# Kernel tuning notes

Measured on AMD Instinct MI355X. Metric: run time of the kernel, lower is better.

The kernel has to match this reference:

```python
"""Hybrid flow-matching backbone: DEPTH DeepNorm post-norm layers over an un-noised context prefix and a latent grid.

Each layer (same weights for context and latent tokens):
  adaLN-modulated stream -> one combined input projection whose columns are split between
    (A) bidirectional multi-scale retention (8 heads, chunkwise-recurrent form, 2D axial rotary on latent q/k,
        per-head GroupNorm, swish output gate), and
    (B) a Conformer convolution module (GLU -> centred depthwise conv width 31 -> LayerNorm -> swish),
  concatenated over head groups -> one output projection -> gated residual with DeepNorm alpha -> LayerNorm;
  then an adaLN-modulated squared-ReLU MLP -> gated residual with alpha -> LayerNorm.
Context tokens are modulated by c_ctx and only read context; latent retention scans start from the final
context state of the same direction; the convolution treats context and latent as separate sequences.

Inputs:  x (BATCH, SEQ, D_MODEL), c (BATCH, D_MODEL), ctx (BATCH, CTX_LEN, D_MODEL), c_ctx (D_MODEL,),
         per-layer weights stacked on a leading DEPTH axis.
Output:  latent stream (BATCH, SEQ, D_MODEL).
"""
import jax
import jax.numpy as jnp
from jax import lax

D_MODEL = 1024
BATCH = 2
SEQ = 16384
DEPTH = 4

GRID_W = 64
CTX_LEN = 256
RET_HEADS = 8
RET_DK = 64
RET_DV = 64
QK_WIDTH = RET_HEADS * RET_DK
RET_WIDTH = RET_HEADS * RET_DV
CONV_CH = 512
CONV_WIDTH = 31
MIX_WIDTH = RET_WIDTH + CONV_CH
D_FF = 4 * D_MODEL
CHUNK = 128
ROPE_BASE = 10000.0
LN_EPS = 1e-5
DEEPNORM_ALPHA = (2 * DEPTH) ** 0.25
DEEPNORM_BETA = (8 * DEPTH) ** -0.25
Q_OFF = 0
K_OFF = Q_OFF + QK_WIDTH
V_OFF = K_OFF + QK_WIDTH
G_OFF = V_OFF + RET_WIDTH
A_OFF = G_OFF + RET_WIDTH
B_OFF = A_OFF + CONV_CH
IN_WIDTH = B_OFF + CONV_CH


def layer_norm(x, w, b):
    xf = x.astype(jnp.float32)
    mu = jnp.mean(xf, axis=-1, keepdims=True)
    var = jnp.mean(jnp.square(xf - mu), axis=-1, keepdims=True)
    y = (xf - mu) * lax.rsqrt(var + LN_EPS)
    return (y * w.astype(jnp.float32) + b.astype(jnp.float32)).astype(x.dtype)


def modulate(h, shift, scale):
    return h * (1.0 + scale) + shift


def adaln(cond, w_ada, b_ada):
    return jnp.split(jax.nn.silu(cond) @ w_ada + b_ada, 6, axis=-1)


def rope_tables(n):
    rows = n // GRID_W
    row = jnp.repeat(jnp.arange(rows, dtype=jnp.float32), GRID_W)
    col = jnp.tile(jnp.arange(GRID_W, dtype=jnp.float32), rows)
    n_freq = RET_DK // 4
    inv = ROPE_BASE ** (-jnp.arange(n_freq, dtype=jnp.float32) / n_freq)
    ang = jnp.concatenate([row[:, None] * inv, col[:, None] * inv], axis=-1)
    return jnp.cos(ang), jnp.sin(ang)


def apply_rope(t, cos, sin):
    c = cos.astype(t.dtype)
    s = sin.astype(t.dtype)
    t1 = t[..., 0::2]
    t2 = t[..., 1::2]
    return jnp.stack([t1 * c - t2 * s, t1 * s + t2 * c], axis=-1).reshape(t.shape)


def split_heads(t, d):
    b, n, _ = t.shape
    return t.reshape(b, n, RET_HEADS, d).transpose(0, 2, 1, 3)


def flip_seq(t):
    return t[:, :, ::-1]


def retention_scan(q, k, v, log_gamma, s0):
    """Chunkwise-recurrent retention S_n = gamma S_{n-1} + k_n^T v_n, o_n = q_n S_n, starting from s0.
    q, k (B, H, N, dk); v (B, H, N, dv); log_gamma (H,) negative; s0 (B, H, dk, dv)."""
    b, h, n, _ = q.shape
    dv = v.shape[-1]
    nc = n // CHUNK
    lg = log_gamma.astype(jnp.float32)[:, None]
    idx = jnp.arange(CHUNK, dtype=jnp.float32)
    diff = idx[:, None] - idx[None, :]
    intra = jnp.where(diff >= 0, jnp.exp(lg[:, :, None] * jnp.maximum(diff, 0.0)), 0.0)
    q_dec = jnp.exp(lg * (idx + 1.0))
    k_dec = jnp.exp(lg * (CHUNK - 1.0 - idx))
    c_dec = jnp.exp(lg * CHUNK)

    def chunks(t):
        return t.astype(jnp.float32).reshape(b, h, nc, CHUNK, t.shape[-1]).transpose(2, 0, 1, 3, 4)

    def step(s, qkv):
        qc, kc, vc = qkv
        scores = jnp.einsum('bhid,bhjd->bhij', qc, kc) * intra
        o = (jnp.einsum('bhij,bhjv->bhiv', scores, vc)
             + jnp.einsum('bhid,bhdv->bhiv', qc * q_dec[..., None], s))
        s = s * c_dec[..., None] + jnp.einsum('bhjd,bhjv->bhdv', kc * k_dec[..., None], vc)
        return s, o

    s_fin, o = lax.scan(step, s0.astype(jnp.float32), (chunks(q), chunks(k), chunks(v)))
    return o.transpose(1, 2, 0, 3, 4).reshape(b, h, n, dv), s_fin


def final_state(k, v, log_gamma):
    length = k.shape[2]
    lg = log_gamma.astype(jnp.float32)[:, None]
    w = jnp.exp(lg * (length - 1.0 - jnp.arange(length, dtype=jnp.float32)))
    return jnp.einsum('bhjd,bhjv->bhdv', k.astype(jnp.float32) * w[..., None], v.astype(jnp.float32))


def retention_readout(o, g, gn_w, gn_b):
    mu = jnp.mean(o, axis=-1, keepdims=True)
    var = jnp.mean(jnp.square(o - mu), axis=-1, keepdims=True)
    on = (o - mu) * lax.rsqrt(var + LN_EPS)
    b, h, n, dv = on.shape
    on = on.transpose(0, 2, 1, 3).reshape(b, n, h * dv)
    on = (on * gn_w.astype(jnp.float32) + gn_b.astype(jnp.float32)).astype(g.dtype)
    return jax.nn.silu(g) * on


def conformer_conv(a, gate, conv_w, conv_b, ln_w, ln_b):
    u = a * jax.nn.sigmoid(gate)
    u = lax.conv_general_dilated(
        u, conv_w[:, None, :], window_strides=(1,),
        padding=[(CONV_WIDTH // 2, CONV_WIDTH // 2)],
        dimension_numbers=('NWC', 'WIO', 'NWC'),
        feature_group_count=CONV_CH) + conv_b
    return jax.nn.silu(layer_norm(u, ln_w, ln_b))


def mixer_output(o_ret, p, gn_w, gn_b, conv_w, conv_b, cln_w, cln_b, w_out):
    ret = retention_readout(o_ret, p[..., G_OFF:A_OFF], gn_w, gn_b)
    conv = conformer_conv(p[..., A_OFF:B_OFF], p[..., B_OFF:IN_WIDTH], conv_w, conv_b, cln_w, cln_b)
    return jnp.concatenate([ret, conv], axis=-1) @ w_out


def mlp_sublayer(h, shift, scale, gate, w1, w2, ln_w, ln_b):
    y = jnp.square(jax.nn.relu(modulate(h, shift, scale) @ w1)) @ w2
    return layer_norm(DEEPNORM_ALPHA * h + gate * y, ln_w, ln_b)


def setup_inputs(seed: int = 0) -> dict:
    key = jax.random.key(seed)
    ks = jax.random.split(key, 22)
    f32 = jnp.float32

    def nrm(k, shape, s):
        return jax.random.normal(k, shape, f32) * s

    base_rate = jnp.log(-jnp.log1p(-(2.0 ** (-5.0 - jnp.arange(RET_HEADS, dtype=f32)))))
    v_scale = jnp.ones((IN_WIDTH,), f32).at[V_OFF:G_OFF].set(DEEPNORM_BETA)
    return {
        'x': nrm(ks[0], (BATCH, SEQ, D_MODEL), 1.0),
        'c': nrm(ks[1], (BATCH, D_MODEL), 1.0),
        'ctx': nrm(ks[2], (BATCH, CTX_LEN, D_MODEL), 1.0),
        'c_ctx': nrm(ks[3], (D_MODEL,), 1.0),
        'w_ada': nrm(ks[4], (DEPTH, D_MODEL, 6 * D_MODEL), 0.5 * D_MODEL ** -0.5),
        'b_ada': nrm(ks[5], (DEPTH, 6 * D_MODEL), 0.01),
        'w_in': nrm(ks[6], (DEPTH, D_MODEL, IN_WIDTH), D_MODEL ** -0.5) * v_scale,
        'ret_log_rate_fwd': base_rate + nrm(ks[7], (DEPTH, RET_HEADS), 0.1),
        'ret_log_rate_bwd': base_rate + nrm(ks[8], (DEPTH, RET_HEADS), 0.1),
        'ret_gn_w': 1.0 + nrm(ks[9], (DEPTH, RET_WIDTH), 0.02),
        'ret_gn_b': nrm(ks[10], (DEPTH, RET_WIDTH), 0.02),
        'conv_w': nrm(ks[11], (DEPTH, CONV_WIDTH, CONV_CH), CONV_WIDTH ** -0.5),
        'conv_b': nrm(ks[12], (DEPTH, CONV_CH), 0.02),
        'conv_ln_w': 1.0 + nrm(ks[13], (DEPTH, CONV_CH), 0.02),
        'conv_ln_b': nrm(ks[14], (DEPTH, CONV_CH), 0.02),
        'w_out': nrm(ks[15], (DEPTH, MIX_WIDTH, D_MODEL), DEEPNORM_BETA * MIX_WIDTH ** -0.5),
        'ln1_w': 1.0 + nrm(ks[16], (DEPTH, D_MODEL), 0.02),
        'ln1_b': nrm(ks[17], (DEPTH, D_MODEL), 0.02),
        'w_ff1': nrm(ks[18], (DEPTH, D_MODEL, D_FF), D_MODEL ** -0.5),
        'w_ff2': nrm(ks[19], (DEPTH, D_FF, D_MODEL), DEEPNORM_BETA * D_FF ** -0.5),
        'ln2_w': 1.0 + nrm(ks[20], (DEPTH, D_MODEL), 0.02),
        'ln2_b': nrm(ks[21], (DEPTH, D_MODEL), 0.02),
    }


def reference(x, c, ctx, c_ctx, w_ada, b_ada, w_in, ret_log_rate_fwd, ret_log_rate_bwd,
              ret_gn_w, ret_gn_b, conv_w, conv_b, conv_ln_w, conv_ln_b, w_out,
              ln1_w, ln1_b, w_ff1, w_ff2, ln2_w, ln2_b):
    n = x.shape[1]
    cos, sin = rope_tables(n)
    zero_state = jnp.zeros((x.shape[0], RET_HEADS, RET_DK, RET_DV), jnp.float32)

    for l in range(DEPTH):
        last = l == DEPTH - 1
        sh1, sc1, g1, sh2, sc2, g2 = [t[:, None, :] for t in adaln(c, w_ada[l], b_ada[l])]
        csh1, csc1, cg1, csh2, csc2, cg2 = adaln(c_ctx, w_ada[l], b_ada[l])
        lg_f = -jnp.exp(ret_log_rate_fwd[l])
        lg_b = -jnp.exp(ret_log_rate_bwd[l])

        hc = modulate(ctx, csh1, csc1)
        if last:
            pkv = hc @ w_in[l][:, K_OFF:G_OFF]
            kc = split_heads(pkv[..., :QK_WIDTH], RET_DK)
            vc = split_heads(pkv[..., QK_WIDTH:], RET_DV)
            s_f = final_state(kc, vc, lg_f)
            s_b = final_state(flip_seq(kc), flip_seq(vc), lg_b)
        else:
            pc = hc @ w_in[l]
            qc = split_heads(pc[..., Q_OFF:K_OFF], RET_DK)
            kc = split_heads(pc[..., K_OFF:V_OFF], RET_DK) * (RET_DK ** -0.5)
            vc = split_heads(pc[..., V_OFF:G_OFF], RET_DV)
            oc_f, s_f = retention_scan(qc, kc, vc, lg_f, zero_state)
            oc_b, s_b = retention_scan(flip_seq(qc), flip_seq(kc), flip_seq(vc), lg_b, zero_state)
            mix_c = mixer_output(oc_f + flip_seq(oc_b), pc, ret_gn_w[l], ret_gn_b[l],
                                 conv_w[l], conv_b[l], conv_ln_w[l], conv_ln_b[l], w_out[l])

        p = modulate(x, sh1, sc1) @ w_in[l]
        q = apply_rope(split_heads(p[..., Q_OFF:K_OFF], RET_DK), cos, sin)
        k = apply_rope(split_heads(p[..., K_OFF:V_OFF], RET_DK), cos, sin) * (RET_DK ** -0.5)
        v = split_heads(p[..., V_OFF:G_OFF], RET_DV)
        o_f, _ = retention_scan(q, k, v, lg_f, s_f)
        o_b, _ = retention_scan(flip_seq(q), flip_seq(k), flip_seq(v), lg_b, s_b)
        mix_x = mixer_output(o_f + flip_seq(o_b), p, ret_gn_w[l], ret_gn_b[l],
                             conv_w[l], conv_b[l], conv_ln_w[l], conv_ln_b[l], w_out[l])
        x = layer_norm(DEEPNORM_ALPHA * x + g1 * mix_x, ln1_w[l], ln1_b[l])
        x = mlp_sublayer(x, sh2, sc2, g2, w_ff1[l], w_ff2[l], ln2_w[l], ln2_b[l])

        if not last:
            ctx = layer_norm(DEEPNORM_ALPHA * ctx + cg1 * mix_c, ln1_w[l], ln1_b[l])
            ctx = mlp_sublayer(ctx, csh2, csc2, cg2, w_ff1[l], w_ff2[l], ln2_w[l], ln2_b[l])

    return x
```

## Files before the change

### kernel.hip

```cpp
#include <hip/hip_runtime.h>
#include <hip/hip_cooperative_groups.h>
#include <cstdio>
namespace cg = cooperative_groups;

#define LAS __attribute__((address_space(3)))
typedef unsigned short bf16_t;
typedef short bf16x8 __attribute__((ext_vector_type(8)));
typedef float f32x4 __attribute__((ext_vector_type(4)));
typedef unsigned u32x4 __attribute__((ext_vector_type(4)));
typedef unsigned u32x2 __attribute__((ext_vector_type(2)));

constexpr int DM = 1024, NLAT = 32768, MTOT = 33280, SEQL = 16384, DEPTH = 4;
constexpr int INW = 3072, DFF = 4096, NRC = 260  ;
constexpr float LN_EPS = 1e-5f;
constexpr float ALPHA = 1.681792830507429f;
constexpr float LOG2E = 1.4426950408889634f;

constexpr size_t OFF_WIN = 0;
constexpr size_t OFF_WOUT = OFF_WIN + (size_t)INW * DM * 2;
constexpr size_t OFF_WFF1 = OFF_WOUT + (size_t)DM * DM * 2;
constexpr size_t OFF_WFF2 = OFF_WFF1 + (size_t)DFF * DM * 2;
constexpr size_t OFF_ADA = OFF_WFF2 + (size_t)DFF * DM * 2;
constexpr size_t OFF_ROPE = OFF_ADA + (size_t)DEPTH * 3 * 6144 * 4;
constexpr size_t OFF_X = OFF_ROPE + 256 * 16 * 8;
constexpr size_t OFF_H = OFF_X + (size_t)MTOT * DM * 4;
constexpr size_t OFF_R = OFF_H + (size_t)MTOT * DM * 2;
constexpr size_t R_QKVG = 0;
constexpr size_t R_U = R_QKVG + (size_t)MTOT * 2048 * 2;
constexpr size_t R_KV = R_U + (size_t)MTOT * 512 * 2;
constexpr size_t R_ST = R_KV + (size_t)2 * NRC * 8 * 4096 * 4;
constexpr size_t R_END = R_ST + (size_t)2 * NRC * 8 * 4096 * 2;
constexpr size_t HM_BYTES = (size_t)MTOT * DFF * 2;
constexpr size_t WS_END = OFF_R + (R_END > HM_BYTES ? R_END : HM_BYTES);
constexpr int LDS_BYTES = 131072;

struct Params {
    const float *x, *c, *ctx, *c_ctx, *w_ada, *b_ada, *w_in, *rate_f, *rate_b, *gn_w, *gn_b, *conv_w, *conv_b, *cln_w, *cln_b, *w_out,
        *ln1_w, *ln1_b, *w_ff1, *w_ff2, *ln2_w, *ln2_b;
    float* out;
    unsigned char* ws;
};

__device__ __forceinline__ unsigned f2bf(float f) { unsigned u = __builtin_bit_cast(unsigned, f); return (u + 0x7fffu + ((u >> 16) & 1u)) >> 16; }
__device__ __forceinline__ float bf2f(unsigned b) { return __builtin_bit_cast(float, b << 16); }
__device__ __forceinline__ float bflo(unsigned u) { return __builtin_bit_cast(float, u << 16); }
__device__ __forceinline__ float bfhi(unsigned u) { return __builtin_bit_cast(float, u & 0xffff0000u); }
__device__ __forceinline__ unsigned cvt_pk_bf16(float lo, float hi) { unsigned r; asm volatile("v_cvt_pk_bf16_f32 %0, %1, %2" : "=v"(r) : "v"(lo), "v"(hi)); return r; }
__device__ __forceinline__ int launder_tid() { int t = threadIdx.x; asm volatile("" : "+v"(t)); return t; }
__device__ __forceinline__ int launder_s(int v) { asm volatile("" : "+s"(v)); return v; }
template <class T> __device__ __forceinline__ T* launder_p(T* q) { asm volatile("" : "+s"(q)); return q; }
__device__ __forceinline__ float sigmoidf_(float v) { return 1.0f / (1.0f + __expf(-v)); }

namespace pg8 {
constexpr int BM = 256, BK = 64, HALF = 128, HTB = HALF * BK * 2, STAGE_BYTES = 8 * HTB, NXCD = 8, WGM = 8;
__host__ __device__ __forceinline__ int lds_byte(int r, int c) { const int st = (r >> 4) * 2 + (c >> 5), rr = r & 15, cc = c & 31, ob = rr * 64 + cc * 2; return st * 1024 + (ob ^ (((ob >> 9) & 1) << 5)); }
__host__ __device__ __forceinline__ void stage_rc(int b, int& R, int& C) { const int st = b / 1024, sb = b % 1024, swz = sb ^ (((sb >> 9) & 1) << 5); R = (st >> 1) * 16 + swz / 64; C = (st & 1) * 32 + (swz % 64) / 2; }
__host__ __device__ __forceinline__ int perm32(int rho) { const int n = rho >> 4, i = rho & 15; return 8 * (i >> 2) + 4 * n + (i & 3); }

struct Unit { int pm, pn; };
struct Gemm { const bf16_t* A; const bf16_t* Bt; int M, N, K; };

struct StaticOrder {
    int nM, nN, nwg, G, c;
    __device__ void init(int M, int N, int G_, int c_) { nM = M / BM; nN = N / BM; nwg = nM * nN; G = G_; c = c_; }
    __device__ bool next(int i, Unit& u) const {
        const long L = (long)i * G + c; if (L >= nwg) return false;
        int wgid = (int)L; { const int q = nwg / NXCD, r = nwg % NXCD, xcd = wgid % NXCD, off = wgid / NXCD; wgid = (xcd < r ? xcd * (q + 1) : r * (q + 1) + (xcd - r) * q) + off; }
        const int nig = WGM * nN, gid = wgid / nig, fm = gid * WGM, gsz = (nM - fm) < WGM ? (nM - fm) : WGM;
        u.pm = fm + ((wgid % nig) % gsz); u.pn = (wgid % nig) / gsz; return true;
    }
};

template <class Epi>
__device__ __forceinline__ void gemm_phase(LAS unsigned char* lds, const Gemm g, const StaticOrder& S, const Epi& E) {
    const int tid = launder_tid(), wid = __builtin_amdgcn_readfirstlane(tid >> 6), lane = tid & 63, wr = wid >> 2, wc = wid & 3, fr = lane & 15, fq = lane >> 4;
    const int K = g.K, nt = K / BK;
    unsigned voffA[2], voffB[2];
#pragma unroll
    for (int i = 0; i < 2; ++i) { int R, C; stage_rc(tid * 16 + i * 8192, R, C); const int Rb = Epi::PERM ? ((R & ~31) + perm32(R & 31)) : R;
        voffA[i] = (unsigned)(R * K + C) * 2u; voffB[i] = (unsigned)(Rb * K + C) * 2u; }
    const size_t kstep = (size_t)(BK * 2);
    const size_t hstep = (size_t)HALF * K * 2;
    const size_t tstep = 2 * hstep;
    const unsigned ldsw = (unsigned)wid * 1024u;
    const int aoff = lds_byte(wr * 64 + fr, fq * 8), boff = lds_byte(wc * 32 + fr, fq * 8);
#define PG8_SA(b, h) (((b) * 2 + (h)) * HTB)
#define PG8_SB(b, h) ((4 + (b) * 2 + (h)) * HTB)
#define PG8_STAGE(bufoff, gbase, voff) do { _Pragma("unroll") for (int _i = 0; _i < 2; ++_i) \
        __builtin_amdgcn_global_load_lds((const unsigned*)((const char*)(gbase) + (voff)[_i]), (LAS unsigned*)(lds + (bufoff) + ldsw + _i * 8192), 16, 0, 0); } while (0)
#define PG8_LDA(dst, b, h) do { _Pragma("unroll") for (int m = 0; m < 4; ++m) _Pragma("unroll") for (int k = 0; k < 2; ++k) dst[m][k] = *(const LAS bf16x8*)(lds + PG8_SA(b, h) + aoff + m * 2048 + k * 1024); } while (0)
#define PG8_LDB(dst, b, h) do { _Pragma("unroll") for (int n = 0; n < 2; ++n) _Pragma("unroll") for (int k = 0; k < 2; ++k) dst[n][k] = *(const LAS bf16x8*)(lds + PG8_SB(b, h) + boff + n * 2048 + k * 1024); } while (0)
#define PG8_MMA(ai, bj, At, Bt) do { __builtin_amdgcn_s_setprio(1); _Pragma("unroll") for (int m = 0; m < 4; ++m) _Pragma("unroll") for (int n = 0; n < 2; ++n) _Pragma("unroll") for (int k = 0; k < 2; ++k) \
        acc[ai][bj][m][n] = __builtin_amdgcn_mfma_f32_16x16x32_bf16(Bt[n][k], At[m][k], acc[ai][bj][m][n], 0, 0, 0); __builtin_amdgcn_s_setprio(0); } while (0)
#define PG8_WAIT_V(n) asm volatile("s_waitcnt vmcnt(" #n ")" ::: "memory")
#define PG8_WAIT_L(n) asm volatile("s_waitcnt lgkmcnt(" #n ")" ::: "memory")
#define PG8_BAR __builtin_amdgcn_s_barrier()
#define PG8_SCHED __builtin_amdgcn_sched_barrier(0)
    Unit cur, nxt; int ui = 0;
    if (!S.next(0, cur)) return;
    f32x4 acc[2][2][4][2];
#pragma unroll
    for (int a = 0; a < 2; ++a)
#pragma unroll
        for (int b = 0; b < 2; ++b)
#pragma unroll
            for (int m = 0; m < 4; ++m)
#pragma unroll
                for (int n = 0; n < 2; ++n) acc[a][b][m][n] = (f32x4){0.f, 0.f, 0.f, 0.f};
    bf16x8 At[4][2], B0[2][2], B1[2][2];
    const char* cA = (const char*)g.A + (size_t)cur.pm * tstep; const char* cB = (const char*)g.Bt + (size_t)cur.pn * tstep;
    PG8_STAGE(PG8_SB(0, 0), cB, voffB); PG8_STAGE(PG8_SB(0, 1), cB + hstep, voffB); PG8_STAGE(PG8_SA(0, 0), cA, voffA); PG8_STAGE(PG8_SA(0, 1), cA + hstep, voffA);
    if (wr == 1) PG8_BAR;
    PG8_WAIT_V(2); PG8_BAR;
    PG8_STAGE(PG8_SB(1, 0), cB + kstep, voffB); PG8_STAGE(PG8_SA(1, 0), cA + kstep, voffA); PG8_STAGE(PG8_SB(1, 1), cB + hstep + kstep, voffB);
    PG8_WAIT_V(6); PG8_BAR;
    for (;;) {
        const bool has_next = S.next(ui + 1, nxt);
        const char* nA = has_next ? (const char*)g.A + (size_t)nxt.pm * tstep : cA; const char* nB = has_next ? (const char*)g.Bt + (size_t)nxt.pn * tstep : cB;
        for (int t = 0; t < nt; t += 2) {
            const bool last = (t == nt - 2);
            const char* a1 = cA + (size_t)(t + 1) * kstep;
            const char* a2 = last ? nA : cA + (size_t)(t + 2) * kstep; const char* b2 = last ? nB : cB + (size_t)(t + 2) * kstep;
            const char* a3 = a2 + kstep; const char* b3 = b2 + kstep;
            PG8_LDB(B0, 0, 0); PG8_LDB(B1, 0, 1); PG8_SCHED; PG8_LDA(At, 0, 0); PG8_STAGE(PG8_SA(1, 1), a1 + hstep, voffA);
            PG8_WAIT_V(8); PG8_WAIT_L(0); PG8_BAR; PG8_MMA(0, 0, At, B0); PG8_MMA(0, 1, At, B1); PG8_BAR; PG8_SCHED;
            PG8_LDA(At, 0, 1); PG8_STAGE(PG8_SB(0, 0), b2, voffB); PG8_STAGE(PG8_SB(0, 1), b2 + hstep, voffB); PG8_STAGE(PG8_SA(0, 0), a2, voffA);
            PG8_WAIT_V(8); PG8_WAIT_L(0); PG8_BAR; PG8_MMA(1, 0, At, B0); PG8_MMA(1, 1, At, B1); PG8_BAR; PG8_SCHED;
            PG8_LDB(B0, 1, 0); PG8_LDB(B1, 1, 1); PG8_SCHED; PG8_LDA(At, 1, 0); PG8_STAGE(PG8_SA(0, 1), a2 + hstep, voffA);
            PG8_WAIT_V(8); PG8_WAIT_L(0); PG8_BAR; PG8_MMA(0, 0, At, B0); PG8_MMA(0, 1, At, B1); PG8_BAR; PG8_SCHED;
            PG8_LDA(At, 1, 1); PG8_STAGE(PG8_SB(1, 0), b3, voffB); PG8_STAGE(PG8_SB(1, 1), b3 + hstep, voffB); PG8_STAGE(PG8_SA(1, 0), a3, voffA);
            PG8_WAIT_V(8); PG8_WAIT_L(0); PG8_BAR; PG8_MMA(1, 0, At, B0); PG8_MMA(1, 1, At, B1); PG8_BAR; PG8_SCHED;
        }
        if (wr == 0) PG8_BAR;
        E(acc, cur, wr, wc, fr, fq);
        if (!has_next) break;
#pragma unroll
        for (int a = 0; a < 2; ++a)
#pragma unroll
            for (int b = 0; b < 2; ++b)
#pragma unroll
                for (int m = 0; m < 4; ++m)
#pragma unroll
                    for (int n = 0; n < 2; ++n) acc[a][b][m][n] = (f32x4){0.f, 0.f, 0.f, 0.f};
        cur = nxt; cA = nA; cB = nB; ++ui;
        if (wr == 1) PG8_BAR;
    }
    PG8_WAIT_V(0);
    PG8_BAR;
#undef PG8_SA
#undef PG8_SB
#undef PG8_STAGE
#undef PG8_LDA
#undef PG8_LDB
#undef PG8_MMA
#undef PG8_WAIT_V
#undef PG8_WAIT_L
#undef PG8_BAR
#undef PG8_SCHED
}
}

struct EpiInProj {
    static constexpr bool PERM = true;
    bf16_t* QKVG; bf16_t* U; const float* rope; int last;
    __device__ __forceinline__ void operator()(const f32x4 (&acc)[2][2][4][2], const pg8::Unit& u, int wr, int wc, int fr, int fq) const {
        const int row0 = u.pm * 256 + wr * 64 + fr;
        const bool is_ctx = u.pm >= 128;
        if (u.pn < 8) {
            const int colb = u.pn * 256 + wc * 32 + 8 * fq;
            const bool do_rope = (u.pn < 4) && !is_ctx;
            const float kscale = (u.pn >= 2 && u.pn < 4 && !(is_ctx && last)) ? 0.125f : 1.0f;
#pragma unroll
            for (int ai = 0; ai < 2; ++ai)
#pragma unroll
                for (int m = 0; m < 4; ++m) {
                    const int row = row0 + ai * 128 + m * 16;
                    f32x4 cs0 = {1.f, 0.f, 1.f, 0.f}, cs1 = {1.f, 0.f, 1.f, 0.f};
                    if (do_rope) { const int pos = (wc & 1) ? (row & 63) : ((row & (SEQL - 1)) >> 6);
                        const f32x4* rp = (const f32x4*)(rope + (size_t)(pos * 16 + 4 * fq) * 2); cs0 = rp[0]; cs1 = rp[1]; }
                    bf16_t* rowp = QKVG + (size_t)row * 2048 + colb;
#pragma unroll
                    for (int bj = 0; bj < 2; ++bj) {
                        f32x4 v0 = acc[ai][bj][m][0], v1 = acc[ai][bj][m][1];
                        if (do_rope) {
                            f32x4 w0, w1;
                            w0[0] = v0[0] * cs0[0] - v0[1] * cs0[1]; w0[1] = v0[0] * cs0[1] + v0[1] * cs0[0];
                            w0[2] = v0[2] * cs0[2] - v0[3] * cs0[3]; w0[3] = v0[2] * cs0[3] + v0[3] * cs0[2];
                            w1[0] = v1[0] * cs1[0] - v1[1] * cs1[1]; w1[1] = v1[0] * cs1[1] + v1[1] * cs1[0];
                            w1[2] = v1[2] * cs1[2] - v1[3] * cs1[3]; w1[3] = v1[2] * cs1[3] + v1[3] * cs1[2];
                            v0 = w0; v1 = w1;
                        }
                        v0 *= kscale; v1 *= kscale;
                        u32x4 w; w.x = cvt_pk_bf16(v0[0], v0[1]); w.y = cvt_pk_bf16(v0[2], v0[3]); w.z = cvt_pk_bf16(v1[0], v1[1]); w.w = cvt_pk_bf16(v1[2], v1[3]);
                        *(u32x4*)(rowp + bj * 128) = w;
                    }
                }
        } else {
            const int colb = (u.pn - 8) * 128 + wc * 32 + 8 * fq;
#pragma unroll
            for (int ai = 0; ai < 2; ++ai)
#pragma unroll
                for (int m = 0; m < 4; ++m) {
                    const int row = row0 + ai * 128 + m * 16;
                    f32x4 a0 = acc[ai][0][m][0], a1 = acc[ai][0][m][1], g0 = acc[ai][1][m][0], g1 = acc[ai][1][m][1];
#pragma unroll
                    for (int j = 0; j < 4; ++j) { a0[j] *= sigmoidf_(g0[j]); a1[j] *= sigmoidf_(g1[j]); }
                    u32x4 w; w.x = cvt_pk_bf16(a0[0], a0[1]); w.y = cvt_pk_bf16(a0[2], a0[3]); w.z = cvt_pk_bf16(a1[0], a1[1]); w.w = cvt_pk_bf16(a1[2], a1[3]);
                    *(u32x4*)(U + (size_t)row * 512 + colb) = w;
                }
        }
    }
};
struct EpiRes {
    static constexpr bool PERM = false;
    float* X; const float* gate;
    __device__ __forceinline__ void operator()(const f32x4 (&acc)[2][2][4][2], const pg8::Unit& u, int wr, int wc, int fr, int fq) const {
        const int row0 = u.pm * 256 + wr * 64 + fr, col0 = u.pn * 256 + wc * 32 + 4 * fq;
        const int cond = u.pm < 64 ? 0 : (u.pm < 128 ? 1 : 2);
        const float* gp = gate + cond * 6144 + col0;
        f32x4 gv[2][2];
#pragma unroll
        for (int bj = 0; bj < 2; ++bj)
#pragma unroll
            for (int n = 0; n < 2; ++n) gv[bj][n] = *(const f32x4*)(gp + bj * 128 + n * 16);
#pragma unroll
        for (int ai = 0; ai < 2; ++ai)
#pragma unroll
            for (int m = 0; m < 4; ++m) { float* rowp = X + (size_t)(row0 + ai * 128 + m * 16) * DM + col0;
#pragma unroll
                for (int bj = 0; bj < 2; ++bj)
#pragma unroll
                    for (int n = 0; n < 2; ++n) { f32x4 xv = *(const f32x4*)(rowp + bj * 128 + n * 16); xv = xv * ALPHA + gv[bj][n] * acc[ai][bj][m][n]; *(f32x4*)(rowp + bj * 128 + n * 16) = xv; } }
    }
};
struct EpiFF1 {
    static constexpr bool PERM = true;
    bf16_t* O;
    __device__ __forceinline__ void operator()(const f32x4 (&acc)[2][2][4][2], const pg8::Unit& u, int wr, int wc, int fr, int fq) const {
        const int row0 = u.pm * 256 + wr * 64 + fr, col0 = u.pn * 256 + wc * 32 + 8 * fq;
#pragma unroll
        for (int ai = 0; ai < 2; ++ai)
#pragma unroll
            for (int m = 0; m < 4; ++m) { bf16_t* rowp = O + (size_t)(row0 + ai * 128 + m * 16) * DFF + col0;
#pragma unroll
                for (int bj = 0; bj < 2; ++bj) { f32x4 v0 = acc[ai][bj][m][0], v1 = acc[ai][bj][m][1];
#pragma unroll
                    for (int j = 0; j < 4; ++j) { float a = fmaxf(v0[j], 0.f), b = fmaxf(v1[j], 0.f); v0[j] = a * a; v1[j] = b * b; }
                    u32x4 w; w.x = cvt_pk_bf16(v0[0], v0[1]); w.y = cvt_pk_bf16(v0[2], v0[3]); w.z = cvt_pk_bf16(v1[0], v1[1]); w.w = cvt_pk_bf16(v1[2], v1[3]);
                    *(u32x4*)(rowp + bj * 128) = w; } }
    }
};

__device__ __forceinline__ void convert_weights(const Params& p, int l, unsigned char* lds_g) {
    const int bid_ = launder_s(blockIdx.x);
    float* ls = (float*)lds_g;
    const int tid = launder_tid();
    for (int t = bid_; t < 3072; t += gridDim.x) {
        const float* W; bf16_t* Wt; int K, N, tt;
        if (t < 768) { W = p.w_in + (size_t)l * DM * INW; Wt = (bf16_t*)(p.ws + OFF_WIN); K = DM; N = INW; tt = t; }
        else if (t < 1024) { W = p.w_out + (size_t)l * DM * DM; Wt = (bf16_t*)(p.ws + OFF_WOUT); K = DM; N = DM; tt = t - 768; }
        else if (t < 2048) { W = p.w_ff1 + (size_t)l * DM * DFF; Wt = (bf16_t*)(p.ws + OFF_WFF1); K = DM; N = DFF; tt = t - 1024; }
        else { W = p.w_ff2 + (size_t)l * DFF * DM; Wt = (bf16_t*)(p.ws + OFF_WFF2); K = DFF; N = DM; tt = t - 2048; }
        const int ntn = N / 64, k0 = (tt / ntn) * 64, n0 = (tt % ntn) * 64;
#pragma unroll
        for (int i = 0; i < 8; ++i) { const int k = (tid >> 6) + 8 * i, n = tid & 63; ls[k * 65 + n] = W[(size_t)(k0 + k) * N + n0 + n]; }
        __syncthreads();
        { const int n = tid >> 3, kk = (tid & 7) * 8;
          float v[8];
#pragma unroll
          for (int j = 0; j < 8; ++j) v[j] = ls[(kk + j) * 65 + n];
          int nn = n0 + n;
          if (t < 768 && nn >= 2048) { const int isb = nn >= 2560; const int cc = nn - (isb ? 2560 : 2048); nn = 2048 + 256 * (cc >> 7) + 128 * isb + (cc & 127); }
          u32x4 w; w.x = cvt_pk_bf16(v[0], v[1]); w.y = cvt_pk_bf16(v[2], v[3]); w.z = cvt_pk_bf16(v[4], v[5]); w.w = cvt_pk_bf16(v[6], v[7]);
          *(u32x4*)(Wt + (size_t)nn * K + k0 + kk) = w; }
        __syncthreads();
    }
}

__device__ __forceinline__ void phase_adaln_rope(const Params& p, unsigned char* lds_g) {
    const int bid_ = launder_s(blockIdx.x);
    float* sc = (float*)lds_g;
    float* red = sc + 3 * 1024;
    const int tid = launder_tid(), wave = tid >> 6, lane = tid & 63;
    for (int e = bid_ * 512 + tid; e < 256 * 16; e += gridDim.x * 512) {
        const int pos = e >> 4, f = e & 15;
        const float inv = powf(10000.0f, -(float)f / 16.0f);
        const float angf = (float)pos * inv;
        double a = (double)angf;
        const double twopi = 6.283185307179586476925;
        a -= twopi * rint(a / twopi);
        const double a2 = a * a;
        double sn = 0.0, cn = 0.0, ts = a, tc = 1.0;
        for (int i = 0; i < 16; ++i) { cn += tc; sn += ts; tc = -tc * a2 / (double)((2 * i + 1) * (2 * i + 2)); ts = -ts * a2 / (double)((2 * i + 2) * (2 * i + 3)); }
        float* rp = (float*)(p.ws + OFF_ROPE);
        rp[2 * e] = (float)cn; rp[2 * e + 1] = (float)sn;
    }
    for (int i = tid; i < 3072; i += 512) { const float v = i < 2048 ? p.c[i] : p.c_ctx[i - 2048]; sc[i] = v * sigmoidf_(v); }
    __syncthreads();
    float* ADA = (float*)(p.ws + OFF_ADA);
    for (int item = bid_; item < DEPTH * 96; item += gridDim.x) {
        const int l = item / 96, n0 = (item % 96) * 64;
        const float* W = p.w_ada + (size_t)l * DM * 6144 + n0 + lane;
        float a0 = 0.f, a1 = 0.f, a2 = 0.f;
        const int kb = wave * 128;
#pragma unroll 8
        for (int k = 0; k < 128; ++k) { const float w = W[(size_t)(kb + k) * 6144]; a0 += sc[kb + k] * w; a1 += sc[1024 + kb + k] * w; a2 += sc[2048 + kb + k] * w; }
        red[(wave * 3 + 0) * 64 + lane] = a0; red[(wave * 3 + 1) * 64 + lane] = a1; red[(wave * 3 + 2) * 64 + lane] = a2;
        __syncthreads();
        if (tid < 192) { const int j = tid >> 6; float s = 0.f;
#pragma unroll
            for (int w = 0; w < 8; ++w) s += red[(w * 3 + j) * 64 + lane];
            ADA[(size_t)(l * 3 + j) * 6144 + n0 + lane] = s + p.b_ada[l * 6144 + n0 + lane]; }
        __syncthreads();
    }
}

__device__ __forceinline__ void row_pass(const Params& p, int nrows, const float* lnw, const float* lnb, const float* ada_l, int sh_idx, bool init, bool final_) {
    const int tid = launder_tid(), wave = tid >> 6, lane = tid & 63;
    float* X = (float*)(p.ws + OFF_X); bf16_t* H = (bf16_t*)(p.ws + OFF_H);
    f32x4 w4[4], b4[4];
    if (!init) {
#pragma unroll
        for (int i = 0; i < 4; ++i) { w4[i] = ((const f32x4*)lnw)[lane + 64 * i]; b4[i] = ((const f32x4*)lnb)[lane + 64 * i]; }
    }
    for (int row = launder_s(blockIdx.x) * 8 + wave; row < nrows; row += gridDim.x * 8) {
        const int cond = row < SEQL ? 0 : (row < NLAT ? 1 : 2);
        const float* src = init ? (row < NLAT ? p.x + (size_t)row * DM : p.ctx + (size_t)(row - NLAT) * DM) : X + (size_t)row * DM;
        f32x4 v[4];
#pragma unroll
        for (int i = 0; i < 4; ++i) v[i] = ((const f32x4*)src)[lane + 64 * i];
        if (!init) {
            float s = 0.f;
#pragma unroll
            for (int i = 0; i < 4; ++i) s += v[i][0] + v[i][1] + v[i][2] + v[i][3];
#pragma unroll
            for (int o = 32; o >= 1; o >>= 1) s += __shfl_xor(s, o);
            const float mean = s * (1.0f / DM);
            float q = 0.f;
#pragma unroll
            for (int i = 0; i < 4; ++i) { v[i] -= mean; q += v[i][0] * v[i][0] + v[i][1] * v[i][1] + v[i][2] * v[i][2] + v[i][3] * v[i][3]; }
#pragma unroll
            for (int o = 32; o >= 1; o >>= 1) q += __shfl_xor(q, o);
            const float rstd = rsqrtf(q * (1.0f / DM) + LN_EPS);
#pragma unroll
            for (int i = 0; i < 4; ++i) v[i] = v[i] * rstd * w4[i] + b4[i];
        }
        if (final_) {
            if (row < NLAT) {
#pragma unroll
                for (int i = 0; i < 4; ++i) ((f32x4*)(p.out + (size_t)row * DM))[lane + 64 * i] = v[i];
            }
        } else {
            const float* shp = ada_l + cond * 6144 + sh_idx * 1024;
#pragma unroll
            for (int i = 0; i < 4; ++i) {
                ((f32x4*)(X + (size_t)row * DM))[lane + 64 * i] = v[i];
                const f32x4 sh = ((const f32x4*)shp)[lane + 64 * i], scl = ((const f32x4*)(shp + 1024))[lane + 64 * i];
                const f32x4 h = v[i] * (scl + 1.0f) + sh;
                u32x2 w; w.x = cvt_pk_bf16(h[0], h[1]); w.y = cvt_pk_bf16(h[2], h[3]);
                ((u32x2*)(H + (size_t)row * DM))[lane + 64 * i] = w;
            }
        }
    }
}

__device__ __forceinline__ void phase_localkv(const Params& p, int l, unsigned char* lds_g) {
    const int bid_ = launder_s(blockIdx.x);
    bf16_t* Kf = (bf16_t*)lds_g; bf16_t* Kb = Kf + 64 * 136; bf16_t* Vt = Kb + 64 * 136;
    const int tid = launder_tid(), wave = tid >> 6, lane = tid & 63, fr = lane & 15, fq = lane >> 4;
    const bf16_t* QKVG = (const bf16_t*)(p.ws + OFF_R + R_QKVG);
    float* KV = (float*)(p.ws + OFF_R + R_KV);
    for (int item = bid_; item < NRC * 8; item += gridDim.x) {
        const int rc = item >> 3, h = item & 7;
        const float lf2 = -__expf(p.rate_f[l * 8 + h]) * LOG2E, lb2 = -__expf(p.rate_b[l * 8 + h]) * LOG2E;
        { const int j = tid >> 2, part = tid & 3;
          const bf16_t* kp = QKVG + (size_t)(rc * 128 + j) * 2048 + 512 + h * 64 + part * 16;
          const u32x4 k0 = *(const u32x4*)kp, k1 = *(const u32x4*)(kp + 8), v0 = *(const u32x4*)(kp + 512), v1 = *(const u32x4*)(kp + 520);
          const float wf = exp2f(lf2 * (float)(127 - j)), wb = exp2f(lb2 * (float)j);
          const unsigned kk[8] = {k0.x, k0.y, k0.z, k0.w, k1.x, k1.y, k1.z, k1.w};
          const unsigned vv[8] = {v0.x, v0.y, v0.z, v0.w, v1.x, v1.y, v1.z, v1.w};
#pragma unroll
          for (int e = 0; e < 8; ++e) {
              const float klo = bflo(kk[e]), khi = bfhi(kk[e]);
              const int d0 = part * 16 + 2 * e;
              Kf[d0 * 136 + j] = (bf16_t)f2bf(klo * wf); Kf[(d0 + 1) * 136 + j] = (bf16_t)f2bf(khi * wf);
              Kb[d0 * 136 + j] = (bf16_t)f2bf(klo * wb); Kb[(d0 + 1) * 136 + j] = (bf16_t)f2bf(khi * wb);
              Vt[d0 * 136 + j] = (bf16_t)(vv[e] & 0xffffu); Vt[(d0 + 1) * 136 + j] = (bf16_t)(vv[e] >> 16);
          } }
        __syncthreads();
        { const int dir = wave >> 2, vt = wave & 3;
          const bf16_t* Kd = dir ? Kb : Kf;
          bf16x8 a[4];
#pragma unroll
          for (int ks = 0; ks < 4; ++ks) a[ks] = *(const bf16x8*)(Vt + (vt * 16 + fr) * 136 + ks * 32 + fq * 8);
          float* KVp = KV + ((size_t)(dir * NRC + rc) * 8 + h) * 4096;
#pragma unroll
          for (int dt = 0; dt < 4; ++dt) {
              f32x4 acc = {0.f, 0.f, 0.f, 0.f};
#pragma unroll
              for (int ks = 0; ks < 4; ++ks) { const bf16x8 b = *(const bf16x8*)(Kd + (dt * 16 + fr) * 136 + ks * 32 + fq * 8); acc = __builtin_amdgcn_mfma_f32_16x16x32_bf16(a[ks], b, acc, 0, 0, 0); }
#pragma unroll
              for (int r = 0; r < 4; ++r) KVp[(vt * 16 + fq * 4 + r) * 64 + dt * 16 + fr] = acc[r];
          } }
        __syncthreads();
    }
}

__device__ __forceinline__ void phase_scan(const Params& p, int l) {
    const float* __restrict__ KV = (const float*)(p.ws + OFF_R + R_KV);
    bf16_t* __restrict__ ST = (bf16_t*)(p.ws + OFF_R + R_ST);
    for (int g = launder_s(blockIdx.x) * 512 + launder_tid(); g < 131072; g += gridDim.x * 512) {
        const int e = g & 4095, h = (g >> 12) & 7, b = (g >> 15) & 1, dir = g >> 16;
        const float lg = -__expf(dir ? p.rate_b[l * 8 + h] : p.rate_f[l * 8 + h]);
        const float decay = __expf(lg * 128.0f);
        float s = 0.f;
        float cur[13], nxt[13];
#define SCAN_IDX(step) ((((size_t)(dir * NRC + ((step) < 2 ? (256 + 2 * b + (dir ? 1 - (step) : (step))) : (128 * b + (dir ? 127 - ((step) - 2) : ((step) - 2))))) * 8 + h) << 12) + e)
#pragma unroll
        for (int i = 0; i < 13; ++i) cur[i] = KV[SCAN_IDX(i)];
        for (int bt = 0; bt < 10; ++bt) {
            if (bt < 9) {
#pragma unroll
                for (int i = 0; i < 13; ++i) nxt[i] = KV[SCAN_IDX((bt + 1) * 13 + i)];
            }
#pragma unroll
            for (int i = 0; i < 13; ++i) { ST[SCAN_IDX(bt * 13 + i)] = (bf16_t)f2bf(s); s = decay * s + cur[i]; }
#pragma unroll
            for (int i = 0; i < 13; ++i) cur[i] = nxt[i];
        }
#undef SCAN_IDX
    }
}

__device__ __forceinline__ void phase_retout(const Params& p, int l, int nitems, unsigned char* lds_g) {
    const int bid_ = launder_s(blockIdx.x);
    bf16_t* Qs = (bf16_t*)lds_g;
    bf16_t* Ks = Qs + 128 * 72;
    bf16_t* Vt = Ks + 128 * 72;
    bf16_t* Ps = Vt + 64 * 136;
    bf16_t* Sf = Ps + 128 * 136;
    bf16_t* Sb = Sf + 64 * 72;
    const int tid = launder_tid(), wave = tid >> 6, lane = tid & 63, fr = lane & 15, fq = lane >> 4;
    const bf16_t* QKVG = (const bf16_t*)(p.ws + OFF_R + R_QKVG);
    const bf16_t* ST = (const bf16_t*)(p.ws + OFF_R + R_ST);
    bf16_t* MIX = (bf16_t*)(p.ws + OFF_H);
    for (int item = bid_; item < nitems; item += gridDim.x) {
        const int rc = item >> 3, h = item & 7;
        const float lf2 = -__expf(p.rate_f[l * 8 + h]) * LOG2E, lb2 = -__expf(p.rate_b[l * 8 + h]) * LOG2E;
        { const int j = tid >> 2, part = tid & 3;
          const bf16_t* qp = QKVG + (size_t)(rc * 128 + j) * 2048 + h * 64 + part * 16;
          const u32x4 q0 = *(const u32x4*)qp, q1 = *(const u32x4*)(qp + 8), k0 = *(const u32x4*)(qp + 512), k1 = *(const u32x4*)(qp + 520);
          const u32x4 v0 = *(const u32x4*)(qp + 1024), v1 = *(const u32x4*)(qp + 1032);
          *(u32x4*)(Qs + j * 72 + part * 16) = q0; *(u32x4*)(Qs + j * 72 + part * 16 + 8) = q1;
          *(u32x4*)(Ks + j * 72 + part * 16) = k0; *(u32x4*)(Ks + j * 72 + part * 16 + 8) = k1;
          const unsigned vv[8] = {v0.x, v0.y, v0.z, v0.w, v1.x, v1.y, v1.z, v1.w};
#pragma unroll
          for (int e = 0; e < 8; ++e) { const int d0 = part * 16 + 2 * e; Vt[d0 * 136 + j] = (bf16_t)(vv[e] & 0xffffu); Vt[(d0 + 1) * 136 + j] = (bf16_t)(vv[e] >> 16); }
          const size_t so = ((size_t)rc * 8 + h) * 4096 + (size_t)tid * 8;
          const u32x4 sf = *(const u32x4*)(ST + so), sb = *(const u32x4*)(ST + (size_t)NRC * 8 * 4096 + so);
          *(u32x4*)(Sf + (tid >> 3) * 72 + (tid & 7) * 8) = sf; *(u32x4*)(Sb + (tid >> 3) * 72 + (tid & 7) * 8) = sb; }
        __syncthreads();
        const int i0 = wave * 16;
        bf16x8 qa[2];
#pragma unroll
        for (int ks = 0; ks < 2; ++ks) qa[ks] = *(const bf16x8*)(Qs + (i0 + fr) * 72 + ks * 32 + fq * 8);
#pragma unroll
        for (int jt = 0; jt < 8; ++jt) {
            f32x4 acc = {0.f, 0.f, 0.f, 0.f};
#pragma unroll
            for (int ks = 0; ks < 2; ++ks) { const bf16x8 kb = *(const bf16x8*)(Ks + (jt * 16 + fr) * 72 + ks * 32 + fq * 8); acc = __builtin_amdgcn_mfma_f32_16x16x32_bf16(qa[ks], kb, acc, 0, 0, 0); }
            const int j = jt * 16 + fr;
#pragma unroll
            for (int r = 0; r < 4; ++r) { const int i = i0 + fq * 4 + r; const int diff = i - j;
                const float mk = diff > 0 ? exp2f(lf2 * (float)diff) : (diff < 0 ? exp2f(lb2 * (float)(-diff)) : 2.0f);
                Ps[i * 136 + j] = (bf16_t)f2bf(acc[r] * mk); }
        }
        __syncthreads();
        bf16x8 pa[4];
#pragma unroll
        for (int ks = 0; ks < 4; ++ks) pa[ks] = *(const bf16x8*)(Ps + (i0 + fr) * 136 + ks * 32 + fq * 8);
        float o[4][4];
        float qdf[4], qdb[4];
#pragma unroll
        for (int r = 0; r < 4; ++r) { const int i = i0 + fq * 4 + r; qdf[r] = exp2f(lf2 * (float)(i + 1)); qdb[r] = exp2f(lb2 * (float)(128 - i)); }
#pragma unroll
        for (int vt = 0; vt < 4; ++vt) {
            f32x4 ao = {0.f, 0.f, 0.f, 0.f}, af = {0.f, 0.f, 0.f, 0.f}, ab = {0.f, 0.f, 0.f, 0.f};
#pragma unroll
            for (int ks = 0; ks < 4; ++ks) { const bf16x8 vb = *(const bf16x8*)(Vt + (vt * 16 + fr) * 136 + ks * 32 + fq * 8); ao = __builtin_amdgcn_mfma_f32_16x16x32_bf16(pa[ks], vb, ao, 0, 0, 0); }
#pragma unroll
            for (int ks = 0; ks < 2; ++ks) { const bf16x8 s1 = *(const bf16x8*)(Sf + (vt * 16 + fr) * 72 + ks * 32 + fq * 8); af = __builtin_amdgcn_mfma_f32_16x16x32_bf16(qa[ks], s1, af, 0, 0, 0);
                                             const bf16x8 s2 = *(const bf16x8*)(Sb + (vt * 16 + fr) * 72 + ks * 32 + fq * 8); ab = __builtin_amdgcn_mfma_f32_16x16x32_bf16(qa[ks], s2, ab, 0, 0, 0); }
#pragma unroll
            for (int r = 0; r < 4; ++r) o[vt][r] = ao[r] + qdf[r] * af[r] + qdb[r] * ab[r];
        }
#pragma unroll
        for (int r = 0; r < 4; ++r) {
            float s = o[0][r] + o[1][r] + o[2][r] + o[3][r];
            s += __shfl_xor(s, 1); s += __shfl_xor(s, 2); s += __shfl_xor(s, 4); s += __shfl_xor(s, 8);
            const float mean = s * (1.0f / 64.0f);
            float q = 0.f;
#pragma unroll
            for (int vt = 0; vt < 4; ++vt) { o[vt][r] -= mean; q += o[vt][r] * o[vt][r]; }
            q += __shfl_xor(q, 1); q += __shfl_xor(q, 2); q += __shfl_xor(q, 4); q += __shfl_xor(q, 8);
            const float rstd = rsqrtf(q * (1.0f / 64.0f) + LN_EPS);
            const int row = rc * 128 + i0 + fq * 4 + r;
#pragma unroll
            for (int vt = 0; vt < 4; ++vt) {
                const int col = h * 64 + vt * 16 + fr;
                float y = o[vt][r] * rstd * p.gn_w[l * 512 + col] + p.gn_b[l * 512 + col];
                y = bf2f(f2bf(y));
                const float g = bf2f((unsigned)QKVG[(size_t)row * 2048 + 1536 + col]);
                MIX[(size_t)row * DM + col] = (bf16_t)f2bf(g * sigmoidf_(g) * y);
            }
        }
        __syncthreads();
    }
}

__device__ __forceinline__ void phase_conv(const Params& p, int l, int nitems, unsigned char* lds_g) {
    const int bid_ = launder_s(blockIdx.x);
    float* tile = (float*)lds_g;
    float* stat = tile + 32 * 512;
    const int tid = launder_tid(), wave = tid >> 6, lane = tid & 63;
    const bf16_t* U = (const bf16_t*)(p.ws + OFF_R + R_U);
    bf16_t* MIX = (bf16_t*)(p.ws + OFF_H);
    float w[31];
#pragma unroll
    for (int k = 0; k < 31; ++k) w[k] = p.conv_w[((size_t)l * 31 + k) * 512 + tid];
    const float cb = p.conv_b[l * 512 + tid], lw = p.cln_w[l * 512 + tid], lb = p.cln_b[l * 512 + tid];
    for (int item = bid_; item < nitems; item += gridDim.x) {
        const int t0 = item * 32;
        int lo, hi;
        if (t0 < NLAT) { lo = t0 & ~(SEQL - 1); hi = lo + SEQL; } else { lo = NLAT + ((t0 - NLAT) & ~255); hi = lo + 256; }
        float acc[32];
#pragma unroll
        for (int t = 0; t < 32; ++t) acc[t] = cb;
#pragma unroll
        for (int r = 0; r < 62; ++r) {
            const int row = t0 - 15 + r;
            float val = 0.f;
            if (row >= lo && row < hi) val = bf2f((unsigned)U[(size_t)row * 512 + tid]);
#pragma unroll
            for (int t = 0; t < 32; ++t) { const int k = r - t; if (k >= 0 && k <= 30) acc[t] += val * w[k]; }
        }
#pragma unroll
        for (int t = 0; t < 32; ++t) tile[t * 512 + tid] = acc[t];
        __syncthreads();
#pragma unroll
        for (int tt = 0; tt < 4; ++tt) {
            const int t = wave * 4 + tt;
            float v[8]; float s = 0.f;
#pragma unroll
            for (int i = 0; i < 8; ++i) { v[i] = tile[t * 512 + lane + 64 * i]; s += v[i]; }
#pragma unroll
            for (int o = 32; o >= 1; o >>= 1) s += __shfl_xor(s, o);
            const float mean = s * (1.0f / 512.0f);
            float q = 0.f;
#pragma unroll
            for (int i = 0; i < 8; ++i) { const float d = v[i] - mean; q += d * d; }
#pragma unroll
            for (int o = 32; o >= 1; o >>= 1) q += __shfl_xor(q, o);
            if (lane == 0) { stat[2 * t] = mean; stat[2 * t + 1] = rsqrtf(q * (1.0f / 512.0f) + LN_EPS); }
        }
        __syncthreads();
#pragma unroll
        for (int t = 0; t < 32; ++t) {
            const float y = (acc[t] - stat[2 * t]) * stat[2 * t + 1] * lw + lb;
            MIX[(size_t)(t0 + t) * DM + 512 + tid] = (bf16_t)f2bf(y * sigmoidf_(y));
        }
        __syncthreads();
    }
}

__global__ void __launch_bounds__(512, 2) fwd_megakernel(Params p) {
    extern __shared__ __attribute__((aligned(16))) unsigned char lds[];
    cg::grid_group grid = cg::this_grid();
    LAS unsigned char* ldsl = (LAS unsigned char*)lds;
    const int G = gridDim.x, bid = blockIdx.x;
    float* X = (float*)(p.ws + OFF_X);
    bf16_t* H = (bf16_t*)(p.ws + OFF_H);
    const float* ADA = (const float*)(p.ws + OFF_ADA);
    bf16_t* WIN = (bf16_t*)(p.ws + OFF_WIN); bf16_t* WOUT = (bf16_t*)(p.ws + OFF_WOUT); bf16_t* WFF1 = (bf16_t*)(p.ws + OFF_WFF1); bf16_t* WFF2 = (bf16_t*)(p.ws + OFF_WFF2);
    bf16_t* QKVG = (bf16_t*)(p.ws + OFF_R + R_QKVG); bf16_t* U = (bf16_t*)(p.ws + OFF_R + R_U); bf16_t* HM = (bf16_t*)(p.ws + OFF_R);

    phase_adaln_rope(p, lds);
    convert_weights(p, 0, lds);
    grid.sync();
    row_pass(p, MTOT, nullptr, nullptr, ADA, 0, true, false);
    grid.sync();

    for (int l = 0; l < DEPTH; ++l) {
        const bool last = (l == DEPTH - 1);
        const int Ml = last ? NLAT : MTOT;
        const float* ada_l = ADA + (size_t)l * 3 * 6144;
        {
            pg8::Gemm g{H, WIN, MTOT, INW, DM}; pg8::StaticOrder S; S.init(MTOT, INW, G, launder_s(blockIdx.x));
            EpiInProj E{QKVG, U, (const float*)(p.ws + OFF_ROPE), last ? 1 : 0};
            pg8::gemm_phase<EpiInProj>(ldsl, g, S, E);
        }
        grid.sync();
        phase_localkv(p, l, lds);
        phase_conv(p, l, Ml / 32, lds);
        grid.sync();
        phase_scan(p, l);
        grid.sync();
        phase_retout(p, l, (Ml / 128) * 8, lds);
        grid.sync();
        {
            pg8::Gemm g{H, WOUT, Ml, DM, DM}; pg8::StaticOrder S; S.init(Ml, DM, G, launder_s(blockIdx.x));
            EpiRes E{X, ada_l + 2 * 1024};
            pg8::gemm_phase<EpiRes>(ldsl, g, S, E);
        }
        grid.sync();
        row_pass(p, Ml, p.ln1_w + l * DM, p.ln1_b + l * DM, ada_l, 3, false, false);
        grid.sync();
        {
            pg8::Gemm g{H, WFF1, Ml, DFF, DM}; pg8::StaticOrder S; S.init(Ml, DFF, G, launder_s(blockIdx.x));
            EpiFF1 E{HM};
            pg8::gemm_phase<EpiFF1>(ldsl, g, S, E);
        }
        grid.sync();
        {
            pg8::Gemm g{HM, WFF2, Ml, DM, DFF}; pg8::StaticOrder S; S.init(Ml, DM, G, launder_s(blockIdx.x));
            EpiRes E{X, ada_l + 5 * 1024};
            pg8::gemm_phase<EpiRes>(ldsl, g, S, E);
        }
        grid.sync();
        if (!last) {
            row_pass(p, MTOT, p.ln2_w + l * DM, p.ln2_b + l * DM, ada_l + 3 * 6144, 0, false, false);
            convert_weights(p, l + 1, lds);
            grid.sync();
        } else {
            row_pass(p, NLAT, p.ln2_w + l * DM, p.ln2_b + l * DM, ada_l, 0, false, true);
        }
    }
}

extern "C" void kernel_launch(void* const* d_in, const int* in_sizes, int n_in, void* d_out, int out_size, void* d_ws, size_t ws_size, hipStream_t stream) {
    static int grid_blocks = 0;
    if (grid_blocks == 0) {
        if (n_in != 22 || ws_size < WS_END) { fprintf(stderr, "kernel_launch: need 22 inputs and %zu bytes of workspace (got %d, %zu)\n", (size_t)WS_END, n_in, ws_size); grid_blocks = -1; return; }
        int dev = 0, cus = 0, per_cu = 0;
        hipGetDevice(&dev);
        hipDeviceGetAttribute(&cus, hipDeviceAttributeMultiprocessorCount, dev);
        hipFuncSetAttribute((const void*)fwd_megakernel, hipFuncAttributeMaxDynamicSharedMemorySize, LDS_BYTES);
        hipOccupancyMaxActiveBlocksPerMultiprocessor(&per_cu, (const void*)fwd_megakernel, 512, LDS_BYTES);
        if (per_cu < 1) { fprintf(stderr, "kernel_launch: occupancy query says %d blocks per CU\n", per_cu); per_cu = 1; }
        (void)hipGetLastError();
        grid_blocks = cus * 1;
    }
    if (grid_blocks < 0) return;
    Params p{};
    const float** pp = (const float**)&p;
    for (int i = 0; i < 22; ++i) pp[i] = (const float*)d_in[i];
    p.out = (float*)d_out; p.ws = (unsigned char*)d_ws;
    void* args[] = {&p};
    hipError_t e = hipLaunchCooperativeKernel((const void*)fwd_megakernel, dim3(grid_blocks), dim3(512), args, LDS_BYTES, stream);
    if (e != hipSuccess) fprintf(stderr, "cooperative launch failed: %s (grid %d)\n", hipGetErrorString(e), grid_blocks);
}
```

Before: 6.704 ms.

## Replace cooperative grid.sync with hierarchical per-XCD atomic barrier

Swaps most grid-wide cooperative syncs for a two-level barrier: blocks first arrive on a per-XCD counter, then one representative per XCD arrives on a top-level counter and releases its local group. This is meant to cut the cross-die atomic traffic and latency of each grid barrier in the megakernel. It adds a memset of control words before every launch, spin loops with a timeout escape, and REP_* debug macros for repeating phases. A timeout that fires would break the barrier silently.

```diff
diff --git a/kernel.hip b/kernel.hip
--- a/kernel.hip
+++ b/kernel.hip
@@ -32,7 +32,11 @@
 constexpr size_t R_END = R_ST + (size_t)2 * NRC * 8 * 4096 * 2;
 constexpr size_t HM_BYTES = (size_t)MTOT * DFF * 2;
 constexpr size_t WS_END = OFF_R + (R_END > HM_BYTES ? R_END : HM_BYTES);
-constexpr int LDS_BYTES = 131072;
+constexpr size_t OFF_CTL = (WS_END + 255) / 256 * 256;
+constexpr int XCD_BAR_WORDS_C = 3456;
+constexpr size_t CTL_BYTES = (size_t)XCD_BAR_WORDS_C * 4;
+constexpr size_t WS_NEED = OFF_CTL + CTL_BYTES;
+constexpr int LDS_BYTES = 131072 + 64;
 
 struct Params {
     const float *x, *c, *ctx, *c_ctx, *w_ada, *b_ada, *w_in, *rate_f, *rate_b, *gn_w, *gn_b, *conv_w, *conv_b, *cln_w, *cln_b, *w_out,
@@ -573,11 +577,84 @@
     }
 }
 
+#define XB_TMO      128
+#define XB_XCNT(j)  (256  + 64 * (j))
+#define XB_XSUB(j)  (1280 + 64 * (j))
+#define XB_XGEN(j)  (2304 + 64 * (j))
+#define XB_TOP      3328
+#define XB_TOPGEN   3392
+#define XB_SPIN_CAP (1u << 20)
+__device__ __forceinline__ unsigned xb_ld(unsigned* p)              { return __hip_atomic_load(p, __ATOMIC_RELAXED, __HIP_MEMORY_SCOPE_AGENT); }
+__device__ __forceinline__ unsigned xb_add(unsigned* p, unsigned v) { return __hip_atomic_fetch_add(p, v, __ATOMIC_RELAXED, __HIP_MEMORY_SCOPE_AGENT); }
+__device__ __forceinline__ unsigned xb_xcc_id() { return (unsigned)__builtin_amdgcn_s_getreg((3 << 11) | 20) & 0xFu; }
+#define XB_SPIN(cond, bar) do { unsigned _sp = 0; while (cond) { __builtin_amdgcn_s_sleep(1); \
+    if ((++_sp & 255u) == 0u) { if (xb_ld(&(bar)[XB_TMO])) break; if (_sp > XB_SPIN_CAP) { atomicAdd(&(bar)[XB_TMO], 1u); break; } } } } while (0)
+struct XcdBarrier { unsigned* bar; unsigned x; volatile LAS unsigned* st; };
+__device__ __forceinline__ XcdBarrier xcd_barrier_post(unsigned* bar, volatile LAS unsigned* st) {
+    XcdBarrier b; b.bar = bar; b.x = xb_xcc_id(); b.st = st;
+    if (threadIdx.x == 0) (void)xb_add(&bar[XB_XCNT(b.x)], 1u);
+    return b;
+}
+__device__ __forceinline__ void xcd_barrier_complete(unsigned* bar, unsigned x, unsigned& nloc, unsigned& nx) {
+    const unsigned G = gridDim.x * gridDim.y * gridDim.z;
+    unsigned sum, cnt, mine, sp = 0u;
+    for (;;) {
+        sum = 0u; cnt = 0u; mine = 0u;
+#pragma unroll
+        for (unsigned j = 0; j < 16; ++j) { const unsigned c = xb_ld(&bar[XB_XCNT(j)]); sum += c; cnt += (c > 0u) ? 1u : 0u; mine = (j == x) ? c : mine; }
+        if (sum == G) break;
+        __builtin_amdgcn_s_sleep(1);
+        if ((++sp & 255u) == 0u) { if (xb_ld(&bar[XB_TMO])) break; if (sp > XB_SPIN_CAP) { atomicAdd(&bar[XB_TMO], 1u); break; } }
+    }
+    nloc = mine > 0u ? mine : 1u; nx = cnt > 0u ? cnt : 1u;
+}
+__device__ __forceinline__ void xcd_barrier(const XcdBarrier& b) {
+    asm volatile("s_waitcnt vmcnt(0)" ::: "memory");
+    __syncthreads();
+    if (threadIdx.x == 0) {
+        unsigned* bar = b.bar;
+        __builtin_amdgcn_s_waitcnt(0);
+        unsigned nloc = b.st[0], nx = b.st[1];
+        if (nloc == 0u) { xcd_barrier_complete(bar, b.x, nloc, nx); b.st[0] = nloc; b.st[1] = nx; }
+        const unsigned old = xb_add(&bar[XB_XSUB(b.x)], 1u);
+        const unsigned gen = old / nloc;
+        if (old + 1u == (gen + 1u) * nloc) {
+            __builtin_amdgcn_fence(__ATOMIC_RELEASE, "agent");
+            asm volatile("s_waitcnt vmcnt(0)" ::: "memory");
+            const unsigned og = xb_add(&bar[XB_TOP], 1u);
+            const unsigned tg = og / nx;
+            if (og + 1u == (tg + 1u) * nx) xb_add(&bar[XB_TOPGEN], 1u);
+            else XB_SPIN(xb_ld(&bar[XB_TOPGEN]) == tg, bar);
+            __builtin_amdgcn_fence(__ATOMIC_ACQUIRE, "agent");
+            xb_add(&bar[XB_XGEN(b.x)], 1u);
+            asm volatile("s_waitcnt vmcnt(0)" ::: "memory");
+        } else {
+            XB_SPIN(xb_ld(&bar[XB_XGEN(b.x)]) == gen, bar);
+            __builtin_amdgcn_fence(__ATOMIC_ACQUIRE, "agent");
+            asm volatile("s_waitcnt vmcnt(0)" ::: "memory");
+        }
+    }
+    __syncthreads();
+}
+
+#ifndef REP_G
+#define REP_G 1
+#endif
+#ifndef REP_N
+#define REP_N 1
+#endif
+#ifndef REP_S
+#define REP_S 1
+#endif
+#define GSYNC() do { for (int r_ = 0; r_ < REP_S; ++r_) xcd_barrier(xbar); } while (0)
 __global__ void __launch_bounds__(512, 2) fwd_megakernel(Params p) {
     extern __shared__ __attribute__((aligned(16))) unsigned char lds[];
     cg::grid_group grid = cg::this_grid();
     LAS unsigned char* ldsl = (LAS unsigned char*)lds;
-    const int G = gridDim.x, bid = blockIdx.x;
+    const int G = gridDim.x;
+    if (threadIdx.x < 16) ((volatile LAS unsigned*)(ldsl + 131072))[threadIdx.x] = 0u;
+    __syncthreads();
+    const XcdBarrier xbar = xcd_barrier_post((unsigned*)(p.ws + OFF_CTL), (volatile LAS unsigned*)(ldsl + 131072));
     float* X = (float*)(p.ws + OFF_X);
     bf16_t* H = (bf16_t*)(p.ws + OFF_H);
     const float* ADA = (const float*)(p.ws + OFF_ADA);
@@ -588,49 +665,49 @@
     convert_weights(p, 0, lds);
     grid.sync();
     row_pass(p, MTOT, nullptr, nullptr, ADA, 0, true, false);
-    grid.sync();
+    GSYNC();
 
     for (int l = 0; l < DEPTH; ++l) {
         const bool last = (l == DEPTH - 1);
         const int Ml = last ? NLAT : MTOT;
         const float* ada_l = ADA + (size_t)l * 3 * 6144;
-        {
+        for (int r_ = 0; r_ < REP_G; ++r_) {
             pg8::Gemm g{H, WIN, MTOT, INW, DM}; pg8::StaticOrder S; S.init(MTOT, INW, G, launder_s(blockIdx.x));
             EpiInProj E{QKVG, U, (const float*)(p.ws + OFF_ROPE), last ? 1 : 0};
             pg8::gemm_phase<EpiInProj>(ldsl, g, S, E);
         }
-        grid.sync();
-        phase_localkv(p, l, lds);
-        phase_conv(p, l, Ml / 32, lds);
-        grid.sync();
-        phase_scan(p, l);
-        grid.sync();
-        phase_retout(p, l, (Ml / 128) * 8, lds);
-        grid.sync();
+        GSYNC();
+        for (int r_ = 0; r_ < REP_N; ++r_) { phase_localkv(p, l, lds);
+        phase_conv(p, l, Ml / 32, lds); }
+        GSYNC();
+        for (int r_ = 0; r_ < REP_N; ++r_) phase_scan(p, l);
+        GSYNC();
+        for (int r_ = 0; r_ < REP_N; ++r_) phase_retout(p, l, (Ml / 128) * 8, lds);
+        GSYNC();
         {
             pg8::Gemm g{H, WOUT, Ml, DM, DM}; pg8::StaticOrder S; S.init(Ml, DM, G, launder_s(blockIdx.x));
             EpiRes E{X, ada_l + 2 * 1024};
             pg8::gemm_phase<EpiRes>(ldsl, g, S, E);
         }
-        grid.sync();
+        GSYNC();
         row_pass(p, Ml, p.ln1_w + l * DM, p.ln1_b + l * DM, ada_l, 3, false, false);
-        grid.sync();
-        {
+        GSYNC();
+        for (int r_ = 0; r_ < REP_G; ++r_) {
             pg8::Gemm g{H, WFF1, Ml, DFF, DM}; pg8::StaticOrder S; S.init(Ml, DFF, G, launder_s(blockIdx.x));
             EpiFF1 E{HM};
             pg8::gemm_phase<EpiFF1>(ldsl, g, S, E);
         }
-        grid.sync();
+        GSYNC();
         {
             pg8::Gemm g{HM, WFF2, Ml, DM, DFF}; pg8::StaticOrder S; S.init(Ml, DM, G, launder_s(blockIdx.x));
             EpiRes E{X, ada_l + 5 * 1024};
             pg8::gemm_phase<EpiRes>(ldsl, g, S, E);
         }
-        grid.sync();
+        GSYNC();
         if (!last) {
             row_pass(p, MTOT, p.ln2_w + l * DM, p.ln2_b + l * DM, ada_l + 3 * 6144, 0, false, false);
             convert_weights(p, l + 1, lds);
-            grid.sync();
+            GSYNC();
         } else {
             row_pass(p, NLAT, p.ln2_w + l * DM, p.ln2_b + l * DM, ada_l, 0, false, true);
         }
@@ -640,7 +717,7 @@
 extern "C" void kernel_launch(void* const* d_in, const int* in_sizes, int n_in, void* d_out, int out_size, void* d_ws, size_t ws_size, hipStream_t stream) {
     static int grid_blocks = 0;
     if (grid_blocks == 0) {
-        if (n_in != 22 || ws_size < WS_END) { fprintf(stderr, "kernel_launch: need 22 inputs and %zu bytes of workspace (got %d, %zu)\n", (size_t)WS_END, n_in, ws_size); grid_blocks = -1; return; }
+        if (n_in != 22 || ws_size < WS_NEED) { fprintf(stderr, "kernel_launch: need 22 inputs and %zu bytes of workspace (got %d, %zu)\n", (size_t)WS_NEED, n_in, ws_size); grid_blocks = -1; return; }
         int dev = 0, cus = 0, per_cu = 0;
         hipGetDevice(&dev);
         hipDeviceGetAttribute(&cus, hipDeviceAttributeMultiprocessorCount, dev);
@@ -651,6 +728,7 @@
         grid_blocks = cus * 1;
     }
     if (grid_blocks < 0) return;
+    if (hipMemsetAsync((char*)d_ws + OFF_CTL, 0, CTL_BYTES, stream) != hipSuccess) { fprintf(stderr, "kernel_launch: memset of barrier words failed\n"); return; }
     Params p{};
     const float** pp = (const float**)&p;
     for (int i = 0; i < 22; ++i) pp[i] = (const float*)d_in[i];
```

Result: faster. 6.012 ms (-10.3%).
